# Performance work log

Hardware: AMD Instinct MI355X
Metric: run time of the kernel (lower is better)

The kernel has to match this reference:

```python
import math
import jax, jax.numpy as jnp
from jax import lax
import numpy as np

D_MODEL = 2048
BATCH = 16
SEQ = 256
DEPTH = 4
DEC_BATCH = 4
DEC_SEQ = 1024
PAST_LEN = 256

GRID_W = 64
MLA_HEADS = 8
MLA_NOPE = 128
MLA_ROPE = 64
MLA_V = 128
Q_LORA = 512
KV_LORA = 256
MLA_WIDTH = MLA_HEADS * MLA_V
FNET_GROUPS = 4
FNET_GROUP_DIM = 128
FNET_WIDTH = FNET_GROUPS * FNET_GROUP_DIM
RWKV_HEADS = 8
RWKV_HEAD_DIM = 64
RWKV_WIDTH = RWKV_HEADS * RWKV_HEAD_DIM
W_LORA = 64
A_LORA = 64
G_LORA = 128
MIX_WIDTH = MLA_WIDTH + FNET_WIDTH + RWKV_WIDTH
IN_SIZES = (Q_LORA, KV_LORA, MLA_ROPE, FNET_WIDTH, 3 * RWKV_WIDTH, W_LORA, A_LORA, G_LORA)
IN_WIDTH = Q_LORA + KV_LORA + MLA_ROPE + FNET_WIDTH + 3 * RWKV_WIDTH + W_LORA + A_LORA + G_LORA
D_FF = 5632
CONV_W = 3
QUERY_BLOCK = 128
ROPE_BASE = 10000.0
EPS = 1e-6
GN_EPS = 64e-5
DECAY_SCALE = math.exp(-0.5)


def _split(x, sizes):
    idx = np.cumsum(sizes)[:-1].tolist()
    return jnp.split(x, idx, axis=-1)


def rmsnorm(x, g):
    x32 = x.astype(jnp.float32)
    y = x32 * lax.rsqrt(jnp.mean(x32 * x32, axis=-1, keepdims=True) + EPS)
    return (y * g.astype(jnp.float32)).astype(x.dtype)


def dwconv3(x, w):
    xp = jnp.pad(x, ((0, 0), (1, 1), (0, 0)))
    return xp[:, :-2] * w[0] + xp[:, 1:-1] * w[1] + xp[:, 2:] * w[2]


def rope_tables(T, dtype):
    rows = T // GRID_W
    t = jnp.arange(rows * GRID_W)
    row = (t // GRID_W).astype(jnp.float32)
    col = (t % GRID_W).astype(jnp.float32)
    n = MLA_ROPE // 4
    inv = ROPE_BASE ** (-jnp.arange(n, dtype=jnp.float32) / n)
    ang = jnp.concatenate([row[:, None] * inv, col[:, None] * inv], axis=-1)
    return jnp.cos(ang).astype(dtype), jnp.sin(ang).astype(dtype)


def apply_rope(x, cos, sin):
    half = MLA_ROPE // 2
    x1, x2 = x[..., :half], x[..., half:]
    return jnp.concatenate([x1 * cos - x2 * sin, x1 * sin + x2 * cos], axis=-1)


def up_kv(c_kv, w_ukv):
    B, T, _ = c_kv.shape
    kv = (c_kv @ w_ukv).reshape(B, T, MLA_HEADS, MLA_NOPE + MLA_V)
    return kv[..., :MLA_NOPE], kv[..., MLA_NOPE:]


def block_attention(q_nope, q_rope, k_nope, k_rope, v):
    B, Tq, H, _ = q_nope.shape
    nb = Tq // QUERY_BLOCK
    scale = (MLA_NOPE + MLA_ROPE) ** -0.5

    def one_block(qs):
        qn, qr = qs
        s = jnp.einsum('bqhd,bkhd->bhqk', qn, k_nope) + jnp.einsum('bqhd,bkd->bhqk', qr, k_rope)
        p = jax.nn.softmax(s.astype(jnp.float32) * scale, axis=-1).astype(v.dtype)
        return jnp.einsum('bhqk,bkhd->bqhd', p, v)

    qn = q_nope.reshape(B, nb, QUERY_BLOCK, H, MLA_NOPE).swapaxes(0, 1)
    qr = q_rope.reshape(B, nb, QUERY_BLOCK, H, MLA_ROPE).swapaxes(0, 1)
    out = lax.map(one_block, (qn, qr))
    return out.swapaxes(0, 1).reshape(B, Tq, H * MLA_V)


def fourier_mix(xf):
    B, T, _ = xf.shape
    z = xf.astype(jnp.float32).reshape(B, T, FNET_GROUPS, FNET_GROUP_DIM)
    out = jnp.fft.fft2(z, axes=(1, 3), norm='ortho').real
    return out.reshape(B, T, FNET_WIDTH).astype(xf.dtype)


def rwkv_scan(r, w, kt, v, kh, a, s0):
    def step(S, inp):
        r_t, w_t, k_t, v_t, kh_t, a_t = inp
        sk = jnp.einsum('bhvk,bhk->bhv', S, kh_t)
        S = (S * w_t[:, :, None, :] - sk[..., None] * (a_t * kh_t)[:, :, None, :]
             + v_t[..., None] * k_t[:, :, None, :])
        return S, jnp.einsum('bhvk,bhk->bhv', S, r_t)

    xs = tuple(jnp.moveaxis(t, 1, 0) for t in (r, w, kt, v, kh, a))
    S, ys = lax.scan(step, s0, xs)
    return jnp.moveaxis(ys, 0, 1), S


def rwkv_mix(rkv, w_lo, a_lo, g_lo, p, s0_f, s0_b):
    B, T, _ = rkv.shape
    f32 = jnp.float32
    r, k, v = jnp.split(dwconv3(rkv, p['rwkv_conv']).astype(f32), 3, axis=-1)
    w_lo, a_lo, g_lo = w_lo.astype(f32), a_lo.astype(f32), g_lo.astype(f32)
    w = jnp.exp(-DECAY_SCALE * jax.nn.sigmoid(
        p['rwkv_w0'][:, None, None, :] + jnp.einsum('btr,drc->dbtc', jnp.tanh(w_lo), p['rwkv_w2'])))
    a = jax.nn.sigmoid(p['rwkv_a0'][:, None, None, :] + jnp.einsum('btr,drc->dbtc', a_lo, p['rwkv_a2']))
    g = jax.nn.sigmoid(g_lo) @ p['rwkv_g2']

    def heads(t):
        return t.reshape(t.shape[:-1] + (RWKV_HEADS, RWKV_HEAD_DIM))

    kappa = heads(k * p['rwkv_k_k'])
    kh = kappa * lax.rsqrt(jnp.sum(kappa * kappa, axis=-1, keepdims=True) + EPS)
    kt = heads(k * (1.0 + (a - 1.0) * p['rwkv_k_a']))
    rh, vh, wh, ah = heads(r), heads(v), heads(w), heads(a)
    y_f, S_f = rwkv_scan(rh, wh[0], kt[0], vh, kh, ah[0], s0_f.astype(f32))

    def flip(t):
        return t[:, ::-1]

    y_b, S_b = rwkv_scan(flip(rh), flip(wh[1]), flip(kt[1]), flip(vh), flip(kh), flip(ah[1]),
                         s0_b.astype(f32))
    y = y_f + flip(y_b)
    mu = jnp.mean(y, axis=-1, keepdims=True)
    var = jnp.mean((y - mu) ** 2, axis=-1, keepdims=True)
    yn = ((y - mu) * lax.rsqrt(var + GN_EPS)).reshape(B, T, RWKV_WIDTH) * p['rwkv_gn_g'] + p['rwkv_gn_b']
    bonus = jnp.sum(rh[None] * kt * heads(p['rwkv_r_k']), axis=-1, keepdims=True).sum(0) * vh
    out = (yn + bonus.reshape(B, T, RWKV_WIDTH)) * g
    return out.astype(rkv.dtype), S_f, S_b


def mixers(h, p, ctx, rope):
    B, T, _ = h.shape
    q_dn, kv_dn, k_rope, xf, rkv, w_lo, a_lo, g_lo = _split(h @ p['w_in'], IN_SIZES)
    q = (rmsnorm(q_dn, p['g_q_norm']) @ p['w_uq']).reshape(B, T, MLA_HEADS, MLA_NOPE + MLA_ROPE)
    q_nope, q_rope = q[..., :MLA_NOPE], q[..., MLA_NOPE:]
    c_kv = rmsnorm(kv_dn, p['g_kv_norm'])
    k_nope, v = up_kv(c_kv, p['w_ukv'])
    if ctx is None:
        k_nope_all, k_rope_all, v_all = k_nope, k_rope, v
        s0_f = jnp.zeros((B, RWKV_HEADS, RWKV_HEAD_DIM, RWKV_HEAD_DIM), jnp.float32)
        s0_b = s0_f
    else:
        ctx_ckv, ctx_krope, s0_f, s0_b = ctx
        cos, sin = rope
        q_rope = apply_rope(q_rope, cos[:, None], sin[:, None])
        k_rope_lat = apply_rope(k_rope, cos, sin)
        ck_nope, cv = up_kv(ctx_ckv.astype(h.dtype), p['w_ukv'])
        k_nope_all = jnp.concatenate([ck_nope, k_nope], axis=1)
        k_rope_all = jnp.concatenate([ctx_krope.astype(h.dtype), k_rope_lat], axis=1)
        v_all = jnp.concatenate([cv, v], axis=1)
    attn = block_attention(q_nope, q_rope, k_nope_all, k_rope_all, v_all)
    four = fourier_mix(xf)
    rw, S_f, S_b = rwkv_mix(rkv, w_lo, a_lo, g_lo, p, s0_f, s0_b)
    mix = jnp.concatenate([attn, four, rw], axis=-1)
    return mix, (c_kv, k_rope, S_f, S_b)


def conv_ffn(h, p):
    u = dwconv3(h @ p['ffn_w_up'], p['ffn_conv']) + p['ffn_conv_b']
    gate, val = jnp.split(u, 2, axis=-1)
    return (jax.nn.silu(gate) * val) @ p['ffn_w_down']


def trunk_layer(x, mod, p, ctx, rope):
    sh1, sc1, g1, sh2, sc2, g2 = jnp.split(mod[:, None, :].astype(x.dtype), 6, axis=-1)
    h = rmsnorm(x, p['g_pre_mix']) * (1.0 + sc1) + sh1
    mix, side = mixers(h, p, ctx, rope)
    x = x + g1 * rmsnorm(mix @ p['w_out'], p['g_post_mix'])
    h = rmsnorm(x, p['g_pre_ffn']) * (1.0 + sc2) + sh2
    x = x + g2 * rmsnorm(conv_ffn(h, p), p['g_post_ffn'])
    return x, side


def setup_inputs(seed: int = 0) -> dict:
    key = jax.random.key(seed)
    ks = jax.random.split(key, 40)

    def nrm(i, shape, scale):
        return jax.random.normal(ks[i], shape, jnp.float32) * scale

    L = DEPTH
    R = RWKV_WIDTH
    return {
        'x_prompt': nrm(0, (BATCH, SEQ, D_MODEL), 1.0),
        'x_sample': nrm(1, (DEC_BATCH, DEC_SEQ, D_MODEL), 1.0),
        'cache_mla_ckv': nrm(2, (DEC_BATCH, L, PAST_LEN, KV_LORA), 1.0),
        'cache_mla_krope': nrm(3, (DEC_BATCH, L, PAST_LEN, MLA_ROPE), 1.0),
        'state_rwkv': nrm(4, (DEC_BATCH, L, 2, RWKV_HEADS, RWKV_HEAD_DIM, RWKV_HEAD_DIM), 0.1),
        'c': nrm(5, (DEC_BATCH, D_MODEL), 1.0),
        'c_ctx': nrm(6, (D_MODEL,), 1.0),
        'w_mod': nrm(7, (L, D_MODEL, 6 * D_MODEL), 0.5 * D_MODEL ** -0.5),
        'b_mod': nrm(8, (L, 6 * D_MODEL), 0.01),
        'g_pre_mix': 1.0 + nrm(9, (L, D_MODEL), 0.05),
        'g_post_mix': 1.0 + nrm(10, (L, D_MODEL), 0.05),
        'g_pre_ffn': 1.0 + nrm(11, (L, D_MODEL), 0.05),
        'g_post_ffn': 1.0 + nrm(12, (L, D_MODEL), 0.05),
        'w_in': nrm(13, (L, D_MODEL, IN_WIDTH), D_MODEL ** -0.5),
        'g_q_norm': 1.0 + nrm(14, (L, Q_LORA), 0.05),
        'w_uq': nrm(15, (L, Q_LORA, MLA_HEADS * (MLA_NOPE + MLA_ROPE)), Q_LORA ** -0.5),
        'g_kv_norm': 1.0 + nrm(16, (L, KV_LORA), 0.05),
        'w_ukv': nrm(17, (L, KV_LORA, MLA_HEADS * (MLA_NOPE + MLA_V)), KV_LORA ** -0.5),
        'rwkv_conv': nrm(18, (L, CONV_W, 3 * R), CONV_W ** -0.5),
        'rwkv_w0': nrm(19, (L, 2, R), 1.0),
        'rwkv_w2': nrm(20, (L, 2, W_LORA, R), 0.5 * W_LORA ** -0.5),
        'rwkv_a0': nrm(21, (L, 2, R), 0.5),
        'rwkv_a2': nrm(22, (L, 2, A_LORA, R), 0.5 * A_LORA ** -0.5),
        'rwkv_g2': nrm(23, (L, G_LORA, R), G_LORA ** -0.5),
        'rwkv_k_k': 0.85 + nrm(24, (L, R), 0.05),
        'rwkv_k_a': 1.0 + nrm(25, (L, R), 0.05),
        'rwkv_r_k': nrm(26, (L, R), 0.1),
        'rwkv_gn_g': 1.0 + nrm(27, (L, R), 0.05),
        'rwkv_gn_b': nrm(28, (L, R), 0.01),
        'w_out': nrm(29, (L, MIX_WIDTH, D_MODEL), MIX_WIDTH ** -0.5),
        'ffn_w_up': nrm(30, (L, D_MODEL, 2 * D_FF), D_MODEL ** -0.5),
        'ffn_conv': nrm(31, (L, CONV_W, 2 * D_FF), CONV_W ** -0.5),
        'ffn_conv_b': nrm(32, (L, 2 * D_FF), 0.01),
        'ffn_w_down': nrm(33, (L, D_FF, D_MODEL), D_FF ** -0.5),
    }


def reference(x_prompt, x_sample, cache_mla_ckv, cache_mla_krope, state_rwkv, c, c_ctx,
              w_mod, b_mod, g_pre_mix, g_post_mix, g_pre_ffn, g_post_ffn,
              w_in, g_q_norm, w_uq, g_kv_norm, w_ukv,
              rwkv_conv, rwkv_w0, rwkv_w2, rwkv_a0, rwkv_a2, rwkv_g2,
              rwkv_k_k, rwkv_k_a, rwkv_r_k, rwkv_gn_g, rwkv_gn_b,
              w_out, ffn_w_up, ffn_conv, ffn_conv_b, ffn_w_down):
# ... rest of the reference not shown
```

## Files before the change

kernel.hip:

```cpp
#include <hip/hip_runtime.h>
#include <cstdio>
#include <cstdint>
namespace pg8 {
#define PG8_LAS __attribute__((address_space(3)))
typedef unsigned short bf16_t;
typedef short bf16x8 __attribute__((ext_vector_type(8)));
typedef float f32x4 __attribute__((ext_vector_type(4)));
typedef unsigned u32x4 __attribute__((ext_vector_type(4)));
constexpr int BM = 256, BK = 64, HALF = 128, HTB = HALF * BK * 2  , STAGE_BYTES = 8 * HTB, NXCD = 8, WGM = 8;

__host__ __device__ __forceinline__ int lds_byte(int r, int c) { const int st = (r >> 4) * 2 + (c >> 5), rr = r & 15, cc = c & 31, ob = rr * 64 + cc * 2; return st * 1024 + (ob ^ (((ob >> 9) & 1) << 5)); }
__host__ __device__ __forceinline__ void stage_rc(int b, int& R, int& C) { const int st = b / 1024, sb = b % 1024, swz = sb ^ (((sb >> 9) & 1) << 5); R = (st >> 1) * 16 + swz / 64; C = (st & 1) * 32 + (swz % 64) / 2; }
__host__ __device__ __forceinline__ int perm32(int rho) { const int n = rho >> 4, i = rho & 15; return 8 * (i >> 2) + 4 * n + (i & 3); }

struct Unit { int pm, pn; };
struct Gemm { const bf16_t* A; const bf16_t* Bt; int M, N, K, lda; };

struct StaticOrder {
    int nM, nN, nwg, G, c;
    __host__ __device__ void init(int M, int N, int G_, int c_) { nM = M / BM; nN = N / BM; nwg = nM * nN; G = G_; c = c_; }
    __host__ __device__ bool next(int i, Unit& u) const {
        const long L = (long)i * G + c; if (L >= nwg) return false;
        int wgid = (int)L; { const int q = nwg / NXCD, r = nwg % NXCD, xcd = wgid % NXCD, off = wgid / NXCD; wgid = (xcd < r ? xcd * (q + 1) : r * (q + 1) + (xcd - r) * q) + off; }
        const int nig = WGM * nN, gid = wgid / nig, fm = gid * WGM, gsz = (nM - fm) < WGM ? (nM - fm) : WGM;
// ... 35 lines not shown
            for (int ai = 0; ai < 2; ++ai)
#pragma unroll
                for (int m = 0; m < 4; ++m) { float* rowp = (float*)O + (size_t)(row0 + ai * HALF + m * 16) * ldc + col0;
#pragma unroll
                    for (int bj = 0; bj < 2; ++bj) { *(f32x4*)(rowp + bj * HALF) = acc[ai][bj][m][0]; *(f32x4*)(rowp + bj * HALF + 4) = acc[ai][bj][m][1]; } }
        } else {
#pragma unroll
            for (int ai = 0; ai < 2; ++ai)
#pragma unroll
                for (int m = 0; m < 4; ++m) { bf16_t* rowp = (bf16_t*)O + (size_t)(row0 + ai * HALF + m * 16) * ldc + col0;
#pragma unroll
                    for (int bj = 0; bj < 2; ++bj) { const f32x4 v0 = acc[ai][bj][m][0], v1 = acc[ai][bj][m][1];
                        u32x4 w; w.x = cvt_pk_bf16(v0[0], v0[1]); w.y = cvt_pk_bf16(v0[2], v0[3]); w.z = cvt_pk_bf16(v1[0], v1[1]); w.w = cvt_pk_bf16(v1[2], v1[3]);
                        *(u32x4*)(rowp + bj * HALF) = w; } }
        }
    }
};
template <class Epi, class Sched, bool ALIGN_EPI = false, bool SP2 = false>
__device__ __forceinline__ void gemm_phase(PG8_LAS unsigned char* lds, const Gemm g, const Sched& S, const Epi& E) {
    int tid_ = threadIdx.x; asm volatile("" : "+v"(tid_));
    const int tid = tid_, wid = __builtin_amdgcn_readfirstlane(tid >> 6), lane = tid & 63, wr = wid >> 2, wc = wid & 3, fr = lane & 15, fq = lane >> 4;
    const int K = g.K, nt = K / BK;
    unsigned voffA[2], voffB[2];
#pragma unroll
    for (int i = 0; i < 2; ++i) { int R, C; stage_rc(tid * 16 + i * 8192, R, C); const int Rb = Epi::PERM ? ((R & ~31) + perm32(R & 31)) : R;
        voffA[i] = (unsigned)(R * g.lda + C) * 2u; voffB[i] = (unsigned)(Rb * K + C) * 2u; }
    const size_t kstep = (size_t)(BK * 2);
    const size_t hstep = (size_t)HALF * K * 2;
    const size_t tstep = 2 * hstep;
    const size_t hstepA = (size_t)HALF * g.lda * 2, tstepA = 2 * hstepA;
// ... 130 lines not shown
constexpr size_t WS_WUP   = WS_WOUT + A256((size_t)4 * DM * DM * 2);
constexpr size_t WS_WDN   = WS_WUP + A256((size_t)4 * UPN * DM * 2);
constexpr size_t WS_H     = WS_WDN + A256((size_t)4 * DM * DFF * 2);
constexpr size_t WS_PROJ  = WS_H + A256((size_t)NTOK * DM * 2);
constexpr size_t WS_QN    = WS_PROJ + A256((size_t)NTOK * INP * 2);
constexpr size_t WS_CKVA  = WS_QN + A256((size_t)NTOK * 512 * 2);
constexpr size_t WS_KR    = WS_CKVA + A256((size_t)KVROWS * 256 * 2);
constexpr size_t WS_AL    = WS_KR + A256((size_t)KVROWS * 64 * 2);
constexpr size_t WS_RC    = WS_AL + A256((size_t)NTOK * 256 * 2);
constexpr size_t WS_KC    = WS_RC + A256((size_t)NTOK * 512 * 4);
constexpr size_t WS_VC    = WS_KC + A256((size_t)NTOK * 512 * 4);
constexpr size_t WS_NK    = WS_VC + A256((size_t)NTOK * 512 * 4);
constexpr size_t WS_Q     = WS_NK + A256((size_t)NTOK * 8 * 4);
constexpr size_t WS_KV    = WS_Q + A256((size_t)NTOK * QW * 2);
constexpr size_t WS_LORA  = WS_KV + A256((size_t)KVROWS * 2048 * 2);
constexpr size_t WS_Y     = WS_LORA + A256((size_t)NTOK * LORAN * 4);
constexpr size_t WS_YF    = WS_Y + A256((size_t)NTOK * 1024 * 2);
constexpr size_t WS_YB    = WS_YF + A256((size_t)NTOK * 512 * 4);
constexpr size_t WS_BON   = WS_YB + A256((size_t)NTOK * 512 * 4);
constexpr size_t WS_MIX   = WS_BON + A256((size_t)2 * NTOK * 8 * 4);
constexpr size_t WS_O     = WS_MIX + A256((size_t)NTOK * DM * 2);
constexpr size_t WS_U     = WS_O + A256((size_t)NTOK * DM * 4);
constexpr size_t WS_ACT   = WS_U + A256((size_t)NTOK * UPN * 2);
constexpr size_t WS_END   = WS_ACT + A256((size_t)NTOK * DFF * 2);
constexpr int CW_TMO = 0, CW_CODE = 1, CW_QUEUE = 64  , CW_BAR = 4096;
constexpr int NPHASES = 2 + 11 * DEPTH;
constexpr int RING_OFF = 0, RING_BYTES = 131072, LDSCTL_OFF = RING_BYTES, MISC_OFF = LDSCTL_OFF + 320, LDS_BYTES = 147456, NWAVES = 8;

#define GAS __attribute__((address_space(1)))
#define LAS __attribute__((address_space(3)))
typedef unsigned short bf16;
typedef unsigned v4u __attribute__((ext_vector_type(4)));
typedef unsigned v2u __attribute__((ext_vector_type(2)));
typedef float f32x4 __attribute__((ext_vector_type(4)));
typedef float f32x2 __attribute__((ext_vector_type(2)));
typedef float f32x16 __attribute__((ext_vector_type(16)));
typedef short bf16x8 __attribute__((ext_vector_type(8)));
typedef short s16x4 __attribute__((ext_vector_type(4)));
typedef GAS unsigned gu32;
#define RLX_AGENT __ATOMIC_RELAXED, __HIP_MEMORY_SCOPE_AGENT
#define LDS_WAIT() asm volatile("s_waitcnt lgkmcnt(0)" ::: "memory")
#define VM_WAIT() asm volatile("s_waitcnt vmcnt(0)" ::: "memory")
// ... 81 lines not shown
        }
    }
    __syncthreads();
}

struct Frame {
    LAS unsigned char* lds;
    volatile LAS unsigned* MISC;
    gu32* ctl;
    int tid, lane, wave, vcu, G;
    const float* const* in;
    float* out; unsigned char* ws;
};
#define WSP(T, off) ((T*)(F.ws + (off)))

__device__ __forceinline__ void p0_transpose_item(const float* W, int K, int N, bf16* WT, LAS float* scr, int item, int lane) {
    const int nblk = N / 32, kb = item / nblk, nb = item % nblk, k0 = 64 * kb, n0 = 32 * nb;
#pragma unroll 8
    for (int i = 0; i < 32; ++i) { const int kk = 2 * i + (lane >> 5); scr[kk * 33 + (lane & 31)] = W[(size_t)(k0 + kk) * N + n0 + (lane & 31)]; }
    LDS_WAIT(); asm volatile("" ::: "memory");
    const int c = lane & 7;
#pragma unroll
    for (int j = 0; j < 4; ++j) { const int n = (lane >> 3) + 8 * j; const LAS float* s = scr + (8 * c) * 33 + n;
        v4u o; o.x = cvtpk(s[0 * 33], s[1 * 33]); o.y = cvtpk(s[2 * 33], s[3 * 33]); o.z = cvtpk(s[4 * 33], s[5 * 33]); o.w = cvtpk(s[6 * 33], s[7 * 33]);
        *(GAS v4u*)(WT + (size_t)(n0 + n) * K + k0 + 8 * c) = o; }
    LDS_WAIT(); asm volatile("" ::: "memory");
}
constexpr int I_IN = (DM / 64) * (INW / 32), I_UQ = (512 / 64) * (QW / 32), I_UKV = (256 / 64) * (2048 / 32), I_OUT = (DM / 64) * (DM / 32), I_UP = (DM / 64) * (UPN / 32), I_DN = (DFF / 64) * (DM / 32);
constexpr int I_LAYER = I_IN + I_UQ + I_UKV + I_OUT + I_UP + I_DN;
__device__ __forceinline__ void convert_wave_item(Frame& F, int l, int r, LAS float* scr) {
    if (r < I_IN) { p0_transpose_item(F.in[I_WIN] + (size_t)l * DM * INW, DM, INW, WSP(bf16, WS_WIN) + (size_t)l * INP * DM, scr, r, F.lane); return; } r -= I_IN;
    if (r < I_UQ) { p0_transpose_item(F.in[I_WUQ] + (size_t)l * 512 * QW, 512, QW, WSP(bf16, WS_WUQ) + (size_t)l * QW * 512, scr, r, F.lane); return; } r -= I_UQ;
    if (r < I_UKV) { p0_transpose_item(F.in[I_WUKV] + (size_t)l * 256 * 2048, 256, 2048, WSP(bf16, WS_WUKV) + (size_t)l * 2048 * 256, scr, r, F.lane); return; } r -= I_UKV;
    if (r < I_OUT) { p0_transpose_item(F.in[I_WOUT] + (size_t)l * DM * DM, DM, DM, WSP(bf16, WS_WOUT) + (size_t)l * DM * DM, scr, r, F.lane); return; } r -= I_OUT;
    if (r < I_UP) { p0_transpose_item(F.in[I_WUP] + (size_t)l * DM * UPN, DM, UPN, WSP(bf16, WS_WUP) + (size_t)l * UPN * DM, scr, r, F.lane); return; } r -= I_UP;
    p0_transpose_item(F.in[I_WDOWN] + (size_t)l * DFF * DM, DFF, DM, WSP(bf16, WS_WDN) + (size_t)l * DM * DFF, scr, r, F.lane);
}
__device__ __forceinline__ void mod_block_item(Frame& F, int l, int ch) {
    LAS float* sc = (LAS float*)(F.lds);
    LAS float* red = (LAS float*)(F.lds + 40960);
    for (int i = F.tid; i < 5 * 2048; i += 512) { const int cd = i >> 11, k = i & 2047; const float x = (cd == 0) ? F.in[I_CCTX][k] : F.in[I_C][(cd - 1) * 2048 + k]; sc[i] = x * sigmoidf_(x); }
    __syncthreads();
    const int kh = F.lane >> 5, c4 = F.lane & 31;
    const float* wp = F.in[I_WMOD] + (size_t)l * DM * 12288 + (size_t)ch * 128 + 4 * c4;
    f32x4 a0 = {0.f, 0.f, 0.f, 0.f}, a1 = a0, a2 = a0, a3 = a0, a4 = a0;
#pragma unroll 8
    for (int i = 0; i < 128; ++i) { const int k = 256 * F.wave + 2 * i + kh; const f32x4 wv = *(const f32x4*)(wp + (size_t)k * 12288);
        a0 += wv * sc[k]; a1 += wv * sc[2048 + k]; a2 += wv * sc[4096 + k]; a3 += wv * sc[6144 + k]; a4 += wv * sc[8192 + k]; }
    const int part = F.wave * 2 + kh;
    *(LAS f32x4*)(red + (part * 5 + 0) * 128 + 4 * c4) = a0; *(LAS f32x4*)(red + (part * 5 + 1) * 128 + 4 * c4) = a1; *(LAS f32x4*)(red + (part * 5 + 2) * 128 + 4 * c4) = a2;
// ... 124 lines not shown
          *(v2u*)(WSP(bf16, WS_CKVA) + (size_t)(NCTX + b * 1280 + j) * 256 + c4) = w; }
      for (long i = gt; i < 1024 * 16; i += NGT) { const int r = (int)(i >> 4), c4 = (int)(i & 15) * 4, b = r >> 8, j = r & 255;
          const f32x4 v = *(const f32x4*)(F.in[I_CKR] + (((size_t)b * DEPTH + l) * 256 + j) * 64 + c4); v2u w; w.x = cvtpk(v.x, v.y); w.y = cvtpk(v.z, v.w);
          *(v2u*)(WSP(bf16, WS_KR) + (size_t)(NCTX + b * 1280 + j) * 64 + c4) = w; } }
}

__device__ __forceinline__ void post_phase(Frame& F, int l) {
    const int gw = F.vcu * NWAVES + F.wave, NGW = F.G * NWAVES, lane = F.lane;
    for (int row = gw; row < NTOK; row += NGW) {
#pragma unroll
        for (int h = 0; h < 8; ++h) { const int c = 64 * h + lane;
            const float y = WSP(float, WS_YF)[(size_t)row * 512 + c] + WSP(float, WS_YB)[(size_t)row * 512 + c];
            const float mu = wave_sum(y) * (1.0f / 64.0f); const float d = y - mu; const float var = wave_sum(d * d) * (1.0f / 64.0f);
            const float yn = d * rsqrtf(var + GN_EPS) * F.in[I_GNG][(size_t)l * 512 + c] + F.in[I_GNB][(size_t)l * 512 + c];
            const float bonus = WSP(float, WS_BON)[(size_t)row * 8 + h] + WSP(float, WS_BON)[(size_t)NTOK * 8 + (size_t)row * 8 + h];
            const float o = (yn + bonus * WSP(float, WS_VC)[(size_t)row * 512 + c]) * WSP(float, WS_LORA)[(size_t)row * LORAN + 2048 + c];
            WSP(bf16, WS_MIX)[(size_t)row * DM + 1536 + c] = f2bf(o); }
    }
}

__device__ __forceinline__ void ffn_act_phase(Frame& F, int l) {
    const int gw = F.vcu * NWAVES + F.wave, NGW = F.G * NWAVES, lane = F.lane;
    const bf16* U = WSP(bf16, WS_U);
    for (int it = gw; it < (NTOK / 32) * 11; it += NGW) {
        const int chunk = it / 11, slab = it % 11, row0 = 32 * chunk, col = 512 * slab + 8 * lane;
        const int s0 = row0 < NCTX ? (row0 & ~255) : NCTX + ((row0 - NCTX) & ~1023), send = s0 + (row0 < NCTX ? 256 : 1024);
        const float* cw = F.in[I_FCONV] + (size_t)l * 3 * UPN; const float* cb = F.in[I_FCONVB] + (size_t)l * UPN;
        float wg[3][8], wv[3][8], bg[8], bv[8];
#pragma unroll
        for (int j = 0; j < 3; ++j)
#pragma unroll
            for (int e = 0; e < 8; ++e) { wg[j][e] = cw[(size_t)j * UPN + col + e]; wv[j][e] = cw[(size_t)j * UPN + DFF + col + e]; }
#pragma unroll
        for (int e = 0; e < 8; ++e) { bg[e] = cb[col + e]; bv[e] = cb[DFF + col + e]; }
        const bf16x8 z8 = {0, 0, 0, 0, 0, 0, 0, 0};
        bf16x8 pg = row0 > s0 ? *(const bf16x8*)(U + (size_t)(row0 - 1) * UPN + col) : z8, pv = row0 > s0 ? *(const bf16x8*)(U + (size_t)(row0 - 1) * UPN + DFF + col) : z8;
        bf16x8 cg = *(const bf16x8*)(U + (size_t)row0 * UPN + col), cv = *(const bf16x8*)(U + (size_t)row0 * UPN + DFF + col);
#pragma unroll 2
        for (int i = 0; i < 32; ++i) { const int row = row0 + i; const bool hn = row + 1 < send;
            const bf16x8 ng = hn ? *(const bf16x8*)(U + (size_t)(row + 1) * UPN + col) : z8, nv = hn ? *(const bf16x8*)(U + (size_t)(row + 1) * UPN + DFF + col) : z8;
            float r[8];
#pragma unroll
            for (int e = 0; e < 8; ++e) { const float g = bf2f(pg[e]) * wg[0][e] + bf2f(cg[e]) * wg[1][e] + bf2f(ng[e]) * wg[2][e] + bg[e];
                const float v = bf2f(pv[e]) * wv[0][e] + bf2f(cv[e]) * wv[1][e] + bf2f(nv[e]) * wv[2][e] + bv[e]; r[e] = g * sigmoidf_(g) * v; }
            v4u w; w.x = cvtpk(r[0], r[1]); w.y = cvtpk(r[2], r[3]); w.z = cvtpk(r[4], r[5]); w.w = cvtpk(r[6], r[7]);
            *(v4u*)(WSP(bf16, WS_ACT) + (size_t)row * DFF + col) = w;
            pg = cg; pv = cv; cg = ng; cv = nv; }
    }
}

constexpr int SC_STEP = 448, SC_BUF = 32 * SC_STEP;
__device__ __forceinline__ void scan_unit(Frame& F, int l, int s, int h, int d) {
    const int tid = F.tid, lane = F.lane, wv = F.wave;
    const int T = s < 16 ? 256 : 1024, row0 = s < 16 ? 256 * s : NCTX + 1024 * (s - 16), NCH = T / 32;
    LAS float* SV = (LAS float*)F.lds;
    LAS float* YS = (LAS float*)(F.lds + 2 * SC_BUF * 4);
    const int rp = lane >> 4, kq = lane & 15, rowA = 8 * wv + 2 * rp;
    f32x2 ST[4];
    if (s >= 16) { const float* sp = F.in[I_ST] + ((((size_t)(s - 16) * DEPTH + l) * 2 + d) * 8 + h) * 4096 + rowA * 64 + 4 * kq; const f32x4 a = *(const f32x4*)sp, b = *(const f32x4*)(sp + 64);
#pragma unroll
        for (int k = 0; k < 4; ++k) ST[k] = (f32x2){a[k], b[k]}; }
    else {
#pragma unroll
        for (int k = 0; k < 4; ++k) ST[k] = (f32x2){0.f, 0.f}; }
    const int si = tid >> 4, sj = tid & 15, sn = sj * 4, cbase = 64 * h + sn;
    const f32x4 w0v = *(const f32x4*)(F.in[I_RW0] + ((size_t)l * 2 + d) * 512 + cbase), a0v = *(const f32x4*)(F.in[I_RA0] + ((size_t)l * 2 + d) * 512 + cbase);
    const f32x4 kkv = *(const f32x4*)(F.in[I_RKK] + (size_t)l * 512 + cbase), kav = *(const f32x4*)(F.in[I_RKA] + (size_t)l * 512 + cbase), rkv = *(const f32x4*)(F.in[I_RRK] + (size_t)l * 512 + cbase);
    float* Yout = WSP(float, d == 0 ? WS_YF : WS_YB); float* BON = WSP(float, WS_BON) + (size_t)d * NTOK * 8;
    const float* RC = WSP(float, WS_RC); const float* KC = WSP(float, WS_KC); const float* VC = WSP(float, WS_VC); const float* NK = WSP(float, WS_NK); const float* LORA = WSP(float, WS_LORA);
    f32x4 gr, gk, gv, gwp, gap; float gnk;
#define SCAN_ROW(c) (row0 + (d == 0 ? 32 * (c) + si : T - 1 - (32 * (c) + si)))
#define SCAN_LOADG(c) do { const size_t row_ = (size_t)SCAN_ROW(c); gr = *(const f32x4*)(RC + row_ * 512 + cbase); gk = *(const f32x4*)(KC + row_ * 512 + cbase); gv = *(const f32x4*)(VC + row_ * 512 + cbase); \
        gwp = *(const f32x4*)(LORA + row_ * LORAN + d * 512 + cbase); gap = *(const f32x4*)(LORA + row_ * LORAN + 1024 + d * 512 + cbase); gnk = NK[row_ * 8 + h]; } while (0)
#define SCAN_WRITES(buf, c) do { const f32x4 kh_ = gk * kkv * gnk; f32x4 w_, a_; \
        _Pragma("unroll") for (int e = 0; e < 4; ++e) { w_[e] = __expf(-DECAY_SCALE * sigmoidf_(w0v[e] + gwp[e])); a_[e] = sigmoidf_(a0v[e] + gap[e]); } \
        const f32x4 b_ = a_ * kh_, kt_ = gk * ((a_ - 1.0f) * kav + 1.0f); const f32x4 bb_ = gr * rkv * kt_, br4_ = b_ * gr, kr4_ = kt_ * gr; \
        const float bon_ = allred16((bb_.x + bb_.y) + (bb_.z + bb_.w)), br_ = allred16((br4_.x + br4_.y) + (br4_.z + br4_.w)), ktr_ = allred16((kr4_.x + kr4_.y) + (kr4_.z + kr4_.w)); \
        if (sj == 0) BON[(size_t)SCAN_ROW(c) * 8 + h] = bon_; \
        LAS float* p_ = SV + (buf) * SC_BUF + si * SC_STEP; *(LAS f32x4*)(p_ + sn) = w_; *(LAS f32x4*)(p_ + 64 + sn) = kh_; *(LAS f32x4*)(p_ + 128 + sn) = b_; *(LAS f32x4*)(p_ + 192 + sn) = kt_; \
        *(LAS f32x4*)(p_ + 256 + sn) = gr; *(LAS f32x4*)(p_ + 320 + 8 * sj) = (f32x4){gv.x, gv.y, br_, ktr_}; *(LAS f32x4*)(p_ + 324 + 8 * sj) = (f32x4){gv.z, gv.w, br_, ktr_}; } while (0)
    SCAN_LOADG(0); SCAN_WRITES(0, 0); __syncthreads();
    const int vo = 4 * kq, ao = 320 + 4 * (4 * wv + rp);
    for (int c = 0; c < NCH; ++c) {
        if (c + 1 < NCH) SCAN_LOADG(c + 1);
        const LAS float* sv = SV + (c & 1) * SC_BUF; LAS float* ys = YS + (c & 1) * 2048;
        f32x4 w4 = *(const LAS f32x4*)(sv + vo), kh4 = *(const LAS f32x4*)(sv + 64 + vo), b4 = *(const LAS f32x4*)(sv + 128 + vo), kt4 = *(const LAS f32x4*)(sv + 192 + vo), r4 = *(const LAS f32x4*)(sv + 256 + vo), ax = *(const LAS f32x4*)(sv + ao);
#pragma unroll 4
        for (int i = 0; i < 32; ++i) {
// ... 257 lines not shown
        const int pb = 2 + 11 * l;
        if (KIND_ON(2) && IN(pb + 0)) {
            for (int rep = 0; rep < NREP(2); ++rep) {
            pg8::Gemm g{WSP(bf16, WS_H), WSP(bf16, WS_WIN) + (size_t)l * INP * DM, NTOK, INP, DM, DM}; pg8::StaticOrder S; S.init(NTOK, INP, F.G, cb);
            pg8::EpiAny E{(void*)WSP(bf16, WS_PROJ), INP, 0};
            pg8::gemm_phase<pg8::EpiAny, pg8::StaticOrder, true, true>(F.lds + RING_OFF, g, S, E); }
            SEAM(pb + 0);
        }
        if (KIND_ON(3) && IN(pb + 1)) { for (int rep = 0; rep < NREP(3); ++rep) { RELANE(); prep_phase(F, l); } SEAM(pb + 1); }
        if (KIND_ON(4) && IN(pb + 2)) {
            for (int gi = 0; gi < 4 * NREP(4); ++gi) {
                const bf16* A_; const bf16* B_; void* O_; int M_, N_, K_, f_, rot_, lda_;
                if ((gi & 3) == 0) { A_ = WSP(bf16, WS_QN); B_ = WSP(bf16, WS_WUQ) + (size_t)l * QW * 512; O_ = WSP(bf16, WS_Q); M_ = NTOK; N_ = QW; K_ = 512; f_ = 0; rot_ = 0; lda_ = 512; }
                else if ((gi & 3) == 1) { A_ = WSP(bf16, WS_PROJ) + OFF_XF; B_ = WSP(bf16, WS_MBD); O_ = WSP(bf16, WS_Y); M_ = NTOK; N_ = 1024; K_ = 512; f_ = 0; rot_ = 192; lda_ = INP; }
                else if ((gi & 3) == 2) { A_ = WSP(bf16, WS_CKVA); B_ = WSP(bf16, WS_WUKV) + (size_t)l * 2048 * 256; O_ = WSP(bf16, WS_KV); M_ = KVROWS; N_ = 2048; K_ = 256; f_ = 0; rot_ = 64; lda_ = 256; }
                else { A_ = WSP(bf16, WS_AL); B_ = WSP(bf16, WS_WL) + (size_t)l * LORAN * 256; O_ = WSP(float, WS_LORA); M_ = NTOK; N_ = LORAN; K_ = 256; f_ = 1; rot_ = 96; lda_ = 256; }
                pg8::Gemm g{A_, B_, M_, N_, K_, lda_}; pg8::StaticOrder S; S.init(M_, N_, F.G, (cb + F.G - rot_ % F.G) % F.G);
                pg8::EpiAny E{O_, N_, f_};
                pg8::gemm_phase<pg8::EpiAny, pg8::StaticOrder, true, true>(F.lds + RING_OFF, g, S, E);
            }
            SEAM(pb + 2);
        }
        if (KIND_ON(5) && IN(pb + 3)) { for (int rep = 0; rep < NREP(5); ++rep) { RELANE(); mixer_phase(F, l + 4 * rep); } SEAM(pb + 3); }
        if (KIND_ON(6) && IN(pb + 4)) { for (int rep = 0; rep < NREP(6); ++rep) { RELANE(); post_phase(F, l); } SEAM(pb + 4); }
        if (KIND_ON(7) && IN(pb + 5)) {
            for (int rep = 0; rep < NREP(7); ++rep) {
            pg8::Gemm g{WSP(bf16, WS_MIX), WSP(bf16, WS_WOUT) + (size_t)l * DM * DM, NTOK, DM, DM, DM}; pg8::StaticOrder S; S.init(NTOK, DM, F.G, cb);
            pg8::EpiAny E{(void*)WSP(float, WS_O), DM, 1};
            pg8::gemm_phase<pg8::EpiAny, pg8::StaticOrder, true, true>(F.lds + RING_OFF, g, S, E); }
            SEAM(pb + 5);
        }
        if (KIND_ON(8) && IN(pb + 6)) { RELANE(); norm_phase<1>(F, l); SEAM(pb + 6); }
        if (KIND_ON(9) && IN(pb + 7)) {
            for (int rep = 0; rep < NREP(9); ++rep) {
            pg8::Gemm g{WSP(bf16, WS_H), WSP(bf16, WS_WUP) + (size_t)l * UPN * DM, NTOK, UPN, DM, DM}; pg8::StaticOrder S; S.init(NTOK, UPN, F.G, cb);
            pg8::EpiAny E{(void*)WSP(bf16, WS_U), UPN, 0};
            pg8::gemm_phase<pg8::EpiAny, pg8::StaticOrder, true, true>(F.lds + RING_OFF, g, S, E); }
            SEAM(pb + 7);
        }
        if (KIND_ON(10) && IN(pb + 8)) { for (int rep = 0; rep < NREP(10); ++rep) { RELANE(); ffn_act_phase(F, l); } SEAM(pb + 8); }
        if (KIND_ON(11) && IN(pb + 9)) {
            for (int rep = 0; rep < NREP(11); ++rep) {
            pg8::Gemm g{WSP(bf16, WS_ACT), WSP(bf16, WS_WDN) + (size_t)l * DM * DFF, NTOK, DM, DFF, DFF}; pg8::StaticOrder S; S.init(NTOK, DM, F.G, cb);
            pg8::EpiAny E{(void*)WSP(float, WS_O), DM, 1};
            pg8::gemm_phase<pg8::EpiAny, pg8::StaticOrder, true, true>(F.lds + RING_OFF, g, S, E); }
            SEAM(pb + 9);
        }
        if (KIND_ON(12) && IN(pb + 10)) { RELANE(); norm_phase<2>(F, l); SEAM(pb + 10); }
    }
#undef IN
#undef SEAM
}

extern "C" void kernel_launch(void* const* d_in, const int* in_sizes, int n_in, void* d_out, int out_size, void* d_ws, size_t ws_size, hipStream_t stream) {
    static int grid = 0;
// ... 28 lines not shown
```

Measured before the change: 5.868 ms.

## Fuse FFN depthwise conv and SwiGLU into up-projection epilogue; store LoRA output in bf16

The FFN up-projection weights are permuted so that each 256-column tile holds matching gate and value columns. This lets the GEMM epilogue apply the width-3 depthwise conv, using DPP lane shifts within a tile plus LDS for halos between waves. It then applies the SiLU gate and writes the activation directly, removing the bf16 intermediate U and its re-read. Conv boundary rows that cross 256-row tiles inside latent segments are saved to a global halo buffer and patched in a small fix-up phase. Separately, the LoRA GEMM output is stored as bf16 instead of fp32 to halve its traffic, at some precision cost in the decay and gate inputs.

```diff
diff --git a/kernel.hip b/kernel.hip
--- a/kernel.hip
+++ b/kernel.hip
@@ -73,6 +73,76 @@
                         u32x4 w; w.x = cvt_pk_bf16(v0[0], v0[1]); w.y = cvt_pk_bf16(v0[2], v0[3]); w.z = cvt_pk_bf16(v1[0], v1[1]); w.w = cvt_pk_bf16(v1[2], v1[3]);
                         *(u32x4*)(rowp + bj * HALF) = w; } }
         }
+    }
+};
+
+template <int CTRL> __device__ __forceinline__ float dpp_keep(float old, float x) { return __builtin_bit_cast(float, __builtin_amdgcn_update_dpp(__builtin_bit_cast(int, old), __builtin_bit_cast(int, x), CTRL, 0xf, 0xf, false)); }
+struct EpiFfnAct {
+    static constexpr bool PERM = true, AFTER_DRAIN = false;
+    bf16_t* ACT; int ldact, dff, upn; const float* cw; const float* cb; float* HG; PG8_LAS unsigned char* hl;
+    __device__ __forceinline__ void operator()(const f32x4 (&acc)[2][2][4][2], const Unit& u, int wr, int wc, int fr, int fq) const {
+        const int colh = wc * 32 + 8 * fq;
+#pragma unroll
+        for (int ai = 0; ai < 2; ++ai)
+#pragma unroll
+            for (int bj = 0; bj < 2; ++bj) { const int q = 2 * ai + wr;
+                if (fr == 0) { const f32x4 v0 = acc[ai][bj][0][0], v1 = acc[ai][bj][0][1]; u32x4 w; w.x = cvt_pk_bf16(v0[0], v0[1]); w.y = cvt_pk_bf16(v0[2], v0[3]); w.z = cvt_pk_bf16(v1[0], v1[1]); w.w = cvt_pk_bf16(v1[2], v1[3]);
+                    *(PG8_LAS u32x4*)(hl + ((q * 2 + 0) * 2 + bj) * 256 + colh * 2) = w; }
+                if (fr == 15) { const f32x4 v0 = acc[ai][bj][3][0], v1 = acc[ai][bj][3][1]; u32x4 w; w.x = cvt_pk_bf16(v0[0], v0[1]); w.y = cvt_pk_bf16(v0[2], v0[3]); w.z = cvt_pk_bf16(v1[0], v1[1]); w.w = cvt_pk_bf16(v1[2], v1[3]);
+                    *(PG8_LAS u32x4*)(hl + ((q * 2 + 1) * 2 + bj) * 256 + colh * 2) = w; } }
+        { float* hg = HG + ((size_t)(u.pm * (dff / 128) + u.pn) * 4) * 256 + colh;
+          if (wr == 0 && fr < 2) {
+#pragma unroll
+              for (int bj = 0; bj < 2; ++bj) { *(f32x4*)(hg + fr * 256 + bj * 128) = acc[0][bj][0][0]; *(f32x4*)(hg + fr * 256 + bj * 128 + 4) = acc[0][bj][0][1]; } }
+          if (wr == 1 && fr >= 14) {
+#pragma unroll
+              for (int bj = 0; bj < 2; ++bj) { *(f32x4*)(hg + (fr - 12) * 256 + bj * 128) = acc[1][bj][3][0]; *(f32x4*)(hg + (fr - 12) * 256 + bj * 128 + 4) = acc[1][bj][3][1]; } } }
+        asm volatile("s_waitcnt lgkmcnt(0)" ::: "memory"); __builtin_amdgcn_s_barrier(); asm volatile("" ::: "memory");
+        const int cg0 = u.pn * 128 + colh;
+        unsigned pk[2][2][4][2];
+#pragma unroll
+        for (int n = 0; n < 2; ++n) {
+            f32x4 wg[3], wv[3];
+#pragma unroll
+            for (int j = 0; j < 3; ++j) { wg[j] = *(const f32x4*)(cw + (size_t)j * upn + cg0 + 4 * n); wv[j] = *(const f32x4*)(cw + (size_t)j * upn + dff + cg0 + 4 * n); }
+            const f32x4 bg = *(const f32x4*)(cb + cg0 + 4 * n), bv = *(const f32x4*)(cb + dff + cg0 + 4 * n);
+#pragma unroll
+            for (int ai = 0; ai < 2; ++ai) { const int q = 2 * ai + wr;
+                f32x4 hp[2], hn[2];
+#pragma unroll
+                for (int bj = 0; bj < 2; ++bj) {
+                    unsigned a0 = 0u, a1 = 0u, b0 = 0u, b1 = 0u;
+                    if (q > 0) { const PG8_LAS unsigned* p = (const PG8_LAS unsigned*)(hl + (((q - 1) * 2 + 1) * 2 + bj) * 256 + colh * 2 + n * 8); a0 = p[0]; a1 = p[1]; }
+                    if (q < 3) { const PG8_LAS unsigned* p = (const PG8_LAS unsigned*)(hl + (((q + 1) * 2 + 0) * 2 + bj) * 256 + colh * 2 + n * 8); b0 = p[0]; b1 = p[1]; }
+                    hp[bj] = (f32x4){__uint_as_float(a0 << 16), __uint_as_float(a0 & 0xffff0000u), __uint_as_float(a1 << 16), __uint_as_float(a1 & 0xffff0000u)};
+                    hn[bj] = (f32x4){__uint_as_float(b0 << 16), __uint_as_float(b0 & 0xffff0000u), __uint_as_float(b1 << 16), __uint_as_float(b1 & 0xffff0000u)}; }
+#pragma unroll
+                for (int m = 0; m < 4; ++m) {
+                    f32x4 cv[2];
+#pragma unroll
+                    for (int bj = 0; bj < 2; ++bj) {
+                        const f32x4 cur = acc[ai][bj][m][n]; f32x4 pv, nx;
+#pragma unroll
+                        for (int e = 0; e < 4; ++e) {
+                            float t = hp[bj][e]; if (m > 0) t = dpp_keep<0x10F>(t, acc[ai][bj][m > 0 ? m - 1 : 0][n][e]);
+                            pv[e] = dpp_keep<0x111>(t, cur[e]);
+                            float s = hn[bj][e]; if (m < 3) s = dpp_keep<0x11F>(s, acc[ai][bj][m < 3 ? m + 1 : 3][n][e]);
+                            nx[e] = dpp_keep<0x101>(s, cur[e]); }
+                        cv[bj] = pv * (bj == 0 ? wg[0] : wv[0]) + cur * (bj == 0 ? wg[1] : wv[1]) + nx * (bj == 0 ? wg[2] : wv[2]) + (bj == 0 ? bg : bv);
+                    }
+                    float r[4];
+#pragma unroll
+                    for (int e = 0; e < 4; ++e) { const float g = cv[0][e]; r[e] = g * __builtin_amdgcn_rcpf(1.0f + __expf(-g)) * cv[1][e]; }
+                    pk[n][ai][m][0] = cvt_pk_bf16(r[0], r[1]); pk[n][ai][m][1] = cvt_pk_bf16(r[2], r[3]);
+                }
+            }
+            __builtin_amdgcn_sched_barrier(0);
+        }
+#pragma unroll
+        for (int ai = 0; ai < 2; ++ai)
+#pragma unroll
+            for (int m = 0; m < 4; ++m) { u32x4 w; w.x = pk[0][ai][m][0]; w.y = pk[0][ai][m][1]; w.z = pk[1][ai][m][0]; w.w = pk[1][ai][m][1];
+                *(u32x4*)(ACT + (size_t)(u.pm * BM + ai * HALF + wr * 64 + m * 16 + fr) * ldact + cg0) = w; }
     }
 };
 template <class Epi, class Sched, bool ALIGN_EPI = false, bool SP2 = false>
@@ -233,18 +303,18 @@
 constexpr size_t WS_Q     = WS_NK + A256((size_t)NTOK * 8 * 4);
 constexpr size_t WS_KV    = WS_Q + A256((size_t)NTOK * QW * 2);
 constexpr size_t WS_LORA  = WS_KV + A256((size_t)KVROWS * 2048 * 2);
-constexpr size_t WS_Y     = WS_LORA + A256((size_t)NTOK * LORAN * 4);
+constexpr size_t WS_Y     = WS_LORA + A256((size_t)NTOK * LORAN * 2);
 constexpr size_t WS_YF    = WS_Y + A256((size_t)NTOK * 1024 * 2);
 constexpr size_t WS_YB    = WS_YF + A256((size_t)NTOK * 512 * 4);
 constexpr size_t WS_BON   = WS_YB + A256((size_t)NTOK * 512 * 4);
 constexpr size_t WS_MIX   = WS_BON + A256((size_t)2 * NTOK * 8 * 4);
 constexpr size_t WS_O     = WS_MIX + A256((size_t)NTOK * DM * 2);
-constexpr size_t WS_U     = WS_O + A256((size_t)NTOK * DM * 4);
-constexpr size_t WS_ACT   = WS_U + A256((size_t)NTOK * UPN * 2);
+constexpr size_t WS_HALO  = WS_O + A256((size_t)NTOK * DM * 4);
+constexpr size_t WS_ACT   = WS_HALO + A256((size_t)32 * 44 * 4 * 256 * 4);
 constexpr size_t WS_END   = WS_ACT + A256((size_t)NTOK * DFF * 2);
 constexpr int CW_TMO = 0, CW_CODE = 1, CW_QUEUE = 64  , CW_BAR = 4096;
 constexpr int NPHASES = 2 + 11 * DEPTH;
-constexpr int RING_OFF = 0, RING_BYTES = 131072, LDSCTL_OFF = RING_BYTES, MISC_OFF = LDSCTL_OFF + 320, LDS_BYTES = 147456, NWAVES = 8;
+constexpr int RING_OFF = 0, RING_BYTES = 131072, LDSCTL_OFF = RING_BYTES, MISC_OFF = LDSCTL_OFF + 320, HALO_OFF = MISC_OFF + 128  , LDS_BYTES = 147456, NWAVES = 8;
 
 #define GAS __attribute__((address_space(1)))
 #define LAS __attribute__((address_space(3)))
@@ -356,8 +426,9 @@
 };
 #define WSP(T, off) ((T*)(F.ws + (off)))
 
-__device__ __forceinline__ void p0_transpose_item(const float* W, int K, int N, bf16* WT, LAS float* scr, int item, int lane) {
+template <bool FFNPERM = false> __device__ __forceinline__ void p0_transpose_item(const float* W, int K, int N, bf16* WT, LAS float* scr, int item, int lane) {
     const int nblk = N / 32, kb = item / nblk, nb = item % nblk, k0 = 64 * kb, n0 = 32 * nb;
+    const int d0 = !FFNPERM ? n0 : (n0 < DFF ? 256 * (n0 >> 7) + (n0 & 127) : 256 * ((n0 - DFF) >> 7) + 128 + ((n0 - DFF) & 127));
 #pragma unroll 8
     for (int i = 0; i < 32; ++i) { const int kk = 2 * i + (lane >> 5); scr[kk * 33 + (lane & 31)] = W[(size_t)(k0 + kk) * N + n0 + (lane & 31)]; }
     LDS_WAIT(); asm volatile("" ::: "memory");
@@ -365,7 +436,7 @@
 #pragma unroll
     for (int j = 0; j < 4; ++j) { const int n = (lane >> 3) + 8 * j; const LAS float* s = scr + (8 * c) * 33 + n;
         v4u o; o.x = cvtpk(s[0 * 33], s[1 * 33]); o.y = cvtpk(s[2 * 33], s[3 * 33]); o.z = cvtpk(s[4 * 33], s[5 * 33]); o.w = cvtpk(s[6 * 33], s[7 * 33]);
-        *(GAS v4u*)(WT + (size_t)(n0 + n) * K + k0 + 8 * c) = o; }
+        *(GAS v4u*)(WT + (size_t)(d0 + n) * K + k0 + 8 * c) = o; }
     LDS_WAIT(); asm volatile("" ::: "memory");
 }
 constexpr int I_IN = (DM / 64) * (INW / 32), I_UQ = (512 / 64) * (QW / 32), I_UKV = (256 / 64) * (2048 / 32), I_OUT = (DM / 64) * (DM / 32), I_UP = (DM / 64) * (UPN / 32), I_DN = (DFF / 64) * (DM / 32);
@@ -375,7 +446,7 @@
     if (r < I_UQ) { p0_transpose_item(F.in[I_WUQ] + (size_t)l * 512 * QW, 512, QW, WSP(bf16, WS_WUQ) + (size_t)l * QW * 512, scr, r, F.lane); return; } r -= I_UQ;
     if (r < I_UKV) { p0_transpose_item(F.in[I_WUKV] + (size_t)l * 256 * 2048, 256, 2048, WSP(bf16, WS_WUKV) + (size_t)l * 2048 * 256, scr, r, F.lane); return; } r -= I_UKV;
     if (r < I_OUT) { p0_transpose_item(F.in[I_WOUT] + (size_t)l * DM * DM, DM, DM, WSP(bf16, WS_WOUT) + (size_t)l * DM * DM, scr, r, F.lane); return; } r -= I_OUT;
-    if (r < I_UP) { p0_transpose_item(F.in[I_WUP] + (size_t)l * DM * UPN, DM, UPN, WSP(bf16, WS_WUP) + (size_t)l * UPN * DM, scr, r, F.lane); return; } r -= I_UP;
+    if (r < I_UP) { p0_transpose_item<true>(F.in[I_WUP] + (size_t)l * DM * UPN, DM, UPN, WSP(bf16, WS_WUP) + (size_t)l * UPN * DM, scr, r, F.lane); return; } r -= I_UP;
     p0_transpose_item(F.in[I_WDOWN] + (size_t)l * DFF * DM, DFF, DM, WSP(bf16, WS_WDN) + (size_t)l * DM * DFF, scr, r, F.lane);
 }
 __device__ __forceinline__ void mod_block_item(Frame& F, int l, int ch) {
@@ -530,39 +601,20 @@
             const float mu = wave_sum(y) * (1.0f / 64.0f); const float d = y - mu; const float var = wave_sum(d * d) * (1.0f / 64.0f);
             const float yn = d * rsqrtf(var + GN_EPS) * F.in[I_GNG][(size_t)l * 512 + c] + F.in[I_GNB][(size_t)l * 512 + c];
             const float bonus = WSP(float, WS_BON)[(size_t)row * 8 + h] + WSP(float, WS_BON)[(size_t)NTOK * 8 + (size_t)row * 8 + h];
-            const float o = (yn + bonus * WSP(float, WS_VC)[(size_t)row * 512 + c]) * WSP(float, WS_LORA)[(size_t)row * LORAN + 2048 + c];
+            const float o = (yn + bonus * WSP(float, WS_VC)[(size_t)row * 512 + c]) * bf2f((short)WSP(bf16, WS_LORA)[(size_t)row * LORAN + 2048 + c]);
             WSP(bf16, WS_MIX)[(size_t)row * DM + 1536 + c] = f2bf(o); }
     }
 }
 
-__device__ __forceinline__ void ffn_act_phase(Frame& F, int l) {
-    const int gw = F.vcu * NWAVES + F.wave, NGW = F.G * NWAVES, lane = F.lane;
-    const bf16* U = WSP(bf16, WS_U);
-    for (int it = gw; it < (NTOK / 32) * 11; it += NGW) {
-        const int chunk = it / 11, slab = it % 11, row0 = 32 * chunk, col = 512 * slab + 8 * lane;
-        const int s0 = row0 < NCTX ? (row0 & ~255) : NCTX + ((row0 - NCTX) & ~1023), send = s0 + (row0 < NCTX ? 256 : 1024);
-        const float* cw = F.in[I_FCONV] + (size_t)l * 3 * UPN; const float* cb = F.in[I_FCONVB] + (size_t)l * UPN;
-        float wg[3][8], wv[3][8], bg[8], bv[8];
-#pragma unroll
-        for (int j = 0; j < 3; ++j)
-#pragma unroll
-            for (int e = 0; e < 8; ++e) { wg[j][e] = cw[(size_t)j * UPN + col + e]; wv[j][e] = cw[(size_t)j * UPN + DFF + col + e]; }
-#pragma unroll
-        for (int e = 0; e < 8; ++e) { bg[e] = cb[col + e]; bv[e] = cb[DFF + col + e]; }
-        const bf16x8 z8 = {0, 0, 0, 0, 0, 0, 0, 0};
-        bf16x8 pg = row0 > s0 ? *(const bf16x8*)(U + (size_t)(row0 - 1) * UPN + col) : z8, pv = row0 > s0 ? *(const bf16x8*)(U + (size_t)(row0 - 1) * UPN + DFF + col) : z8;
-        bf16x8 cg = *(const bf16x8*)(U + (size_t)row0 * UPN + col), cv = *(const bf16x8*)(U + (size_t)row0 * UPN + DFF + col);
-#pragma unroll 2
-        for (int i = 0; i < 32; ++i) { const int row = row0 + i; const bool hn = row + 1 < send;
-            const bf16x8 ng = hn ? *(const bf16x8*)(U + (size_t)(row + 1) * UPN + col) : z8, nv = hn ? *(const bf16x8*)(U + (size_t)(row + 1) * UPN + DFF + col) : z8;
-            float r[8];
-#pragma unroll
-            for (int e = 0; e < 8; ++e) { const float g = bf2f(pg[e]) * wg[0][e] + bf2f(cg[e]) * wg[1][e] + bf2f(ng[e]) * wg[2][e] + bg[e];
-                const float v = bf2f(pv[e]) * wv[0][e] + bf2f(cv[e]) * wv[1][e] + bf2f(nv[e]) * wv[2][e] + bv[e]; r[e] = g * sigmoidf_(g) * v; }
-            v4u w; w.x = cvtpk(r[0], r[1]); w.y = cvtpk(r[2], r[3]); w.z = cvtpk(r[4], r[5]); w.w = cvtpk(r[6], r[7]);
-            *(v4u*)(WSP(bf16, WS_ACT) + (size_t)row * DFF + col) = w;
-            pg = cg; pv = cv; cg = ng; cv = nv; }
-    }
+__device__ __forceinline__ void ffn_fix_phase(Frame& F, int l) {
+    const long gt = (long)F.vcu * 512 + F.tid, NGT = (long)F.G * 512;
+    const float* cw = F.in[I_FCONV] + (size_t)l * 3 * UPN; const float* cb = F.in[I_FCONVB] + (size_t)l * UPN; const float* HG = WSP(float, WS_HALO);
+    for (long i = gt; i < 12L * DFF; i += NGT) { const int sb = (int)(i / DFF), c = (int)(i % DFF), pmA = 16 + 4 * (sb / 3) + (sb % 3), pn = c >> 7, ch = c & 127;
+        const float* hA = HG + ((size_t)(pmA * (DFF / 128) + pn) * 4) * 256 + ch; const float* hB = hA + (size_t)(DFF / 128) * 4 * 256;
+        const float wg0 = cw[c], wg1 = cw[UPN + c], wg2 = cw[2 * UPN + c], wv0 = cw[DFF + c], wv1 = cw[UPN + DFF + c], wv2 = cw[2 * UPN + DFF + c], bg = cb[c], bv = cb[DFF + c];
+        const float gA254 = hA[2 * 256], gA255 = hA[3 * 256], gB0 = hB[0], gB1 = hB[256], vA254 = hA[2 * 256 + 128], vA255 = hA[3 * 256 + 128], vB0 = hB[128], vB1 = hB[256 + 128];
+        { const float g = wg0 * gA254 + wg1 * gA255 + wg2 * gB0 + bg, v = wv0 * vA254 + wv1 * vA255 + wv2 * vB0 + bv; WSP(bf16, WS_ACT)[(size_t)(256 * pmA + 255) * DFF + c] = f2bf(g * sigmoidf_(g) * v); }
+        { const float g = wg0 * gA255 + wg1 * gB0 + wg2 * gB1 + bg, v = wv0 * vA255 + wv1 * vB0 + wv2 * vB1 + bv; WSP(bf16, WS_ACT)[(size_t)(256 * pmA + 256) * DFF + c] = f2bf(g * sigmoidf_(g) * v); } }
 }
 
 constexpr int SC_STEP = 448, SC_BUF = 32 * SC_STEP;
@@ -583,11 +635,12 @@
     const f32x4 w0v = *(const f32x4*)(F.in[I_RW0] + ((size_t)l * 2 + d) * 512 + cbase), a0v = *(const f32x4*)(F.in[I_RA0] + ((size_t)l * 2 + d) * 512 + cbase);
     const f32x4 kkv = *(const f32x4*)(F.in[I_RKK] + (size_t)l * 512 + cbase), kav = *(const f32x4*)(F.in[I_RKA] + (size_t)l * 512 + cbase), rkv = *(const f32x4*)(F.in[I_RRK] + (size_t)l * 512 + cbase);
     float* Yout = WSP(float, d == 0 ? WS_YF : WS_YB); float* BON = WSP(float, WS_BON) + (size_t)d * NTOK * 8;
-    const float* RC = WSP(float, WS_RC); const float* KC = WSP(float, WS_KC); const float* VC = WSP(float, WS_VC); const float* NK = WSP(float, WS_NK); const float* LORA = WSP(float, WS_LORA);
+    const float* RC = WSP(float, WS_RC); const float* KC = WSP(float, WS_KC); const float* VC = WSP(float, WS_VC); const float* NK = WSP(float, WS_NK); const bf16* LORA = WSP(bf16, WS_LORA);
     f32x4 gr, gk, gv, gwp, gap; float gnk;
 #define SCAN_ROW(c) (row0 + (d == 0 ? 32 * (c) + si : T - 1 - (32 * (c) + si)))
 #define SCAN_LOADG(c) do { const size_t row_ = (size_t)SCAN_ROW(c); gr = *(const f32x4*)(RC + row_ * 512 + cbase); gk = *(const f32x4*)(KC + row_ * 512 + cbase); gv = *(const f32x4*)(VC + row_ * 512 + cbase); \
-        gwp = *(const f32x4*)(LORA + row_ * LORAN + d * 512 + cbase); gap = *(const f32x4*)(LORA + row_ * LORAN + 1024 + d * 512 + cbase); gnk = NK[row_ * 8 + h]; } while (0)
+        { const s16x4 a_ = *(const s16x4*)(LORA + row_ * LORAN + d * 512 + cbase), b_ = *(const s16x4*)(LORA + row_ * LORAN + 1024 + d * 512 + cbase); \
+          gwp = (f32x4){bf2f(a_[0]), bf2f(a_[1]), bf2f(a_[2]), bf2f(a_[3])}; gap = (f32x4){bf2f(b_[0]), bf2f(b_[1]), bf2f(b_[2]), bf2f(b_[3])}; } gnk = NK[row_ * 8 + h]; } while (0)
 #define SCAN_WRITES(buf, c) do { const f32x4 kh_ = gk * kkv * gnk; f32x4 w_, a_; \
         _Pragma("unroll") for (int e = 0; e < 4; ++e) { w_[e] = __expf(-DECAY_SCALE * sigmoidf_(w0v[e] + gwp[e])); a_[e] = sigmoidf_(a0v[e] + gap[e]); } \
         const f32x4 b_ = a_ * kh_, kt_ = gk * ((a_ - 1.0f) * kav + 1.0f); const f32x4 bb_ = gr * rkv * kt_, br4_ = b_ * gr, kr4_ = kt_ * gr; \
@@ -875,7 +928,7 @@
                 if ((gi & 3) == 0) { A_ = WSP(bf16, WS_QN); B_ = WSP(bf16, WS_WUQ) + (size_t)l * QW * 512; O_ = WSP(bf16, WS_Q); M_ = NTOK; N_ = QW; K_ = 512; f_ = 0; rot_ = 0; lda_ = 512; }
                 else if ((gi & 3) == 1) { A_ = WSP(bf16, WS_PROJ) + OFF_XF; B_ = WSP(bf16, WS_MBD); O_ = WSP(bf16, WS_Y); M_ = NTOK; N_ = 1024; K_ = 512; f_ = 0; rot_ = 192; lda_ = INP; }
                 else if ((gi & 3) == 2) { A_ = WSP(bf16, WS_CKVA); B_ = WSP(bf16, WS_WUKV) + (size_t)l * 2048 * 256; O_ = WSP(bf16, WS_KV); M_ = KVROWS; N_ = 2048; K_ = 256; f_ = 0; rot_ = 64; lda_ = 256; }
-                else { A_ = WSP(bf16, WS_AL); B_ = WSP(bf16, WS_WL) + (size_t)l * LORAN * 256; O_ = WSP(float, WS_LORA); M_ = NTOK; N_ = LORAN; K_ = 256; f_ = 1; rot_ = 96; lda_ = 256; }
+                else { A_ = WSP(bf16, WS_AL); B_ = WSP(bf16, WS_WL) + (size_t)l * LORAN * 256; O_ = WSP(bf16, WS_LORA); M_ = NTOK; N_ = LORAN; K_ = 256; f_ = 0; rot_ = 96; lda_ = 256; }
                 pg8::Gemm g{A_, B_, M_, N_, K_, lda_}; pg8::StaticOrder S; S.init(M_, N_, F.G, (cb + F.G - rot_ % F.G) % F.G);
                 pg8::EpiAny E{O_, N_, f_};
                 pg8::gemm_phase<pg8::EpiAny, pg8::StaticOrder, true, true>(F.lds + RING_OFF, g, S, E);
@@ -895,11 +948,11 @@
         if (KIND_ON(9) && IN(pb + 7)) {
             for (int rep = 0; rep < NREP(9); ++rep) {
             pg8::Gemm g{WSP(bf16, WS_H), WSP(bf16, WS_WUP) + (size_t)l * UPN * DM, NTOK, UPN, DM, DM}; pg8::StaticOrder S; S.init(NTOK, UPN, F.G, cb);
-            pg8::EpiAny E{(void*)WSP(bf16, WS_U), UPN, 0};
-            pg8::gemm_phase<pg8::EpiAny, pg8::StaticOrder, true, true>(F.lds + RING_OFF, g, S, E); }
+            pg8::EpiFfnAct E{WSP(bf16, WS_ACT), DFF, DFF, UPN, F.in[I_FCONV] + (size_t)l * 3 * UPN, F.in[I_FCONVB] + (size_t)l * UPN, WSP(float, WS_HALO), F.lds + HALO_OFF};
+            pg8::gemm_phase<pg8::EpiFfnAct, pg8::StaticOrder, true, true>(F.lds + RING_OFF, g, S, E); }
             SEAM(pb + 7);
         }
-        if (KIND_ON(10) && IN(pb + 8)) { for (int rep = 0; rep < NREP(10); ++rep) { RELANE(); ffn_act_phase(F, l); } SEAM(pb + 8); }
+        if (KIND_ON(10) && IN(pb + 8)) { for (int rep = 0; rep < NREP(10); ++rep) { RELANE(); ffn_fix_phase(F, l); } SEAM(pb + 8); }
         if (KIND_ON(11) && IN(pb + 9)) {
             for (int rep = 0; rep < NREP(11); ++rep) {
             pg8::Gemm g{WSP(bf16, WS_ACT), WSP(bf16, WS_WDN) + (size_t)l * DM * DFF, NTOK, DM, DFF, DFF}; pg8::StaticOrder S; S.init(NTOK, DM, F.G, cb);
```

Measured after the change: 5.574 ms. 1.05x faster.
